# Performance work log

Hardware: AMD Instinct MI355X
Metric: run time of the kernel (lower is better)

Reference implementation:

```python
"""Hybrid decoder trunk: DEPTH layers of a single pre-norm mixer sub-layer with three parallel
causal token mixers (xLSTM mLSTM, FoX forgetting attention, multi-scale causal pooling), merged by
per-channel sigmoid gates (Griffin-style), followed by one output projection and a residual add.
A final RMSNorm closes the trunk.

Input  x: (BATCH, SEQ, D_MODEL) float32
Output  : (BATCH, SEQ, D_MODEL)
"""
import jax, jax.numpy as jnp
from jax import lax
import numpy as np

D_MODEL = 1024
BATCH = 2
SEQ = 8192
DEPTH = 2

ML_HEADS = 4
ML_WIDTH = D_MODEL
ML_HEAD_DIM = ML_WIDTH // ML_HEADS
ML_CHUNK = 64
CONV_WIDTH = 4
FOX_HEADS = 8
FOX_WIDTH = D_MODEL
FOX_HEAD_DIM = FOX_WIDTH // FOX_HEADS
Q_BLOCK = 128
POOL_GROUPS = 4
POOL_WIDTH = D_MODEL
POOL_GROUP_DIM = POOL_WIDTH // POOL_GROUPS
POOL_WINDOWS = (2, 4, 8, 16)
N_BRANCH = 3
EPS = 1e-6

SPLIT_SIZES = ((ML_WIDTH,) * 5 + (ML_HEADS,) * 2 + (FOX_WIDTH,) * 4 + (FOX_HEADS,)
               + (POOL_WIDTH,) * 2 + (N_BRANCH * D_MODEL,))
N_IN = sum(SPLIT_SIZES)
SPLIT_POINTS = tuple(np.cumsum(SPLIT_SIZES)[:-1].tolist())


def rmsnorm(x, g):
    xf = x.astype(jnp.float32)
    r = lax.rsqrt(jnp.mean(xf * xf, axis=-1, keepdims=True) + EPS)
    return (xf * r).astype(x.dtype) * g


def causal_depthwise_conv(x, w):
    K = w.shape[0]
    S = x.shape[1]
    xp = jnp.pad(x, ((0, 0), (K - 1, 0), (0, 0)))
    out = xp[:, 0:S] * w[0]
    for kk in range(1, K):
        out = out + xp[:, kk:kk + S] * w[kk]
    return out


def mlstm_chunkwise(q, k, v, i_pre, f_pre):
    """Stabilised mLSTM, chunkwise-parallel. q,k,v: (B,S,H,dh); i_pre,f_pre: (B,S,H).
    Returns h: (B,S,H,dh) float32 (before output gate)."""
    B, S, H, dh = q.shape
    L = ML_CHUNK
    nc = S // L
    q = q.astype(jnp.float32) * (dh ** -0.5)
    k = k.astype(jnp.float32)
    v = v.astype(jnp.float32)
    log_f = jax.nn.log_sigmoid(f_pre.astype(jnp.float32))
    i_g = i_pre.astype(jnp.float32)

    def to_chunks(a):
        a = a.reshape((B, nc, L, H) + a.shape[3:])
        return jnp.moveaxis(a, (1, 3), (0, 2))

    tri = jnp.tril(jnp.ones((L, L), dtype=bool))

    def step(carry, inp):
        C, n, m = carry
        qc, kc, vc, ic, fc = inp
        b = jnp.cumsum(fc, axis=-1)
        D = b[..., :, None] - b[..., None, :] + ic[..., None, :]
        D = jnp.where(tri, D, -jnp.inf)
        inter = b + m[..., None]
        m_t = jnp.maximum(inter, jnp.max(D, axis=-1))
        w_inter = jnp.exp(inter - m_t)
        P = jnp.exp(D - m_t[..., None]) * jnp.einsum('bhtd,bhsd->bhts', qc, kc)
        num = (w_inter[..., None] * jnp.einsum('bhvk,bhtk->bhtv', C, qc)
               + jnp.einsum('bhts,bhsv->bhtv', P, vc))
        den = w_inter * jnp.einsum('bhk,bhtk->bht', n, qc) + jnp.sum(P, axis=-1)
        h = num / jnp.maximum(jnp.abs(den), jnp.exp(-m_t))[..., None]
        bL = b[..., -1]
        dec = bL[..., None] - b + ic
        m_new = jnp.maximum(bL + m, jnp.max(dec, axis=-1))
        w_s = jnp.exp(dec - m_new[..., None])
        w_old = jnp.exp(bL + m - m_new)
        C_new = w_old[..., None, None] * C + jnp.einsum('bhsv,bhsk->bhvk', vc * w_s[..., None], kc)
        n_new = w_old[..., None] * n + jnp.einsum('bhs,bhsk->bhk', w_s, kc)
        return (C_new, n_new, m_new), h

    init = (jnp.zeros((B, H, dh, dh), jnp.float32),
            jnp.zeros((B, H, dh), jnp.float32),
            jnp.zeros((B, H), jnp.float32))
    _, hs = lax.scan(step, init, (to_chunks(q), to_chunks(k), to_chunks(v),
                                  to_chunks(i_g), to_chunks(log_f)))
    hs = jnp.moveaxis(hs, (0, 2), (1, 3))
    return hs.reshape(B, S, H, dh)


def forgetting_attention(q, k, v, f_pre):
    """FoX causal softmax attention with cumulative log-forget bias, swept in 128-query blocks.
    q,k,v: (B,S,H,dh); f_pre: (B,S,H). Returns (B,S,H,dh)."""
    B, S, H, dh = q.shape
    scale = dh ** -0.5
    q = jnp.moveaxis(q, 2, 1)
    k = jnp.moveaxis(k, 2, 1)
    v = jnp.moveaxis(v, 2, 1)
    F = jnp.moveaxis(jnp.cumsum(jax.nn.log_sigmoid(f_pre.astype(jnp.float32)), axis=1), 2, 1)
    k_pos = jnp.arange(S)

    def block(i):
        start = i * Q_BLOCK
        qb = lax.dynamic_slice_in_dim(q, start, Q_BLOCK, axis=2)
        Fb = lax.dynamic_slice_in_dim(F, start, Q_BLOCK, axis=2)
        s = (jnp.einsum('bhqd,bhkd->bhqk', qb, k).astype(jnp.float32) * scale
             + Fb[..., :, None] - F[..., None, :])
        q_pos = start + jnp.arange(Q_BLOCK)
        s = jnp.where(k_pos[None, :] <= q_pos[:, None], s, -jnp.inf)
        p = jax.nn.softmax(s, axis=-1).astype(v.dtype)
        return jnp.einsum('bhqk,bhkd->bhqd', p, v)

    out = lax.map(block, jnp.arange(S // Q_BLOCK))
    out = jnp.moveaxis(out, 0, 2).reshape(B, H, S, dh)
    return jnp.moveaxis(out, 1, 2)


def multiscale_pool(u, pool_w, pool_scale):
    """Causal multi-scale pooling: group g averages a trailing window POOL_WINDOWS[g]
    (cumulative-sum form) minus the token itself, then a per-group linear map and a
    per-channel scale. u: (B,S,POOL_WIDTH)."""
    B, S, W = u.shape
    uf = u.astype(jnp.float32)
    cs = jnp.concatenate([jnp.zeros((B, 1, W), jnp.float32), jnp.cumsum(uf, axis=1)], axis=1)
    cs = cs.reshape(B, S + 1, POOL_GROUPS, POOL_GROUP_DIM)
    ug = uf.reshape(B, S, POOL_GROUPS, POOL_GROUP_DIM)
    t = jnp.arange(S)[:, None]
    win = jnp.array(POOL_WINDOWS, dtype=jnp.int32)[None, :]
    lo = jnp.maximum(t + 1 - win, 0)
    g_idx = jnp.arange(POOL_GROUPS)[None, :]
    win_sum = cs[:, 1:] - cs[:, lo, g_idx]
    cnt = jnp.minimum(t + 1, win).astype(jnp.float32)
    d = win_sum / cnt[None, :, :, None] - ug
    y = jnp.einsum('bsgc,gcd->bsgd', d, pool_w.astype(jnp.float32)).reshape(B, S, W)
    return (y * pool_scale).astype(u.dtype)


def hybrid_layer(x, norm_g, w_in, conv_w, ml_bi, ml_bf, ml_norm_g, fox_bf,
                 pool_w, pool_scale, w_branch, w_out):
    B, S, _ = x.shape
    h = rmsnorm(x, norm_g)
    proj = jnp.einsum('bsd,dn->bsn', h, w_in)
    (aq, ak, av, ao, az, ai, af, bq, bk, bv, bz, bf, cu, cz, gates) = jnp.split(proj, SPLIT_POINTS, axis=-1)

    qk = jax.nn.silu(causal_depthwise_conv(jnp.concatenate([aq, ak], axis=-1), conv_w))
    aq, ak = jnp.split(qk, 2, axis=-1)
    hA = mlstm_chunkwise(aq.reshape(B, S, ML_HEADS, ML_HEAD_DIM),
                         ak.reshape(B, S, ML_HEADS, ML_HEAD_DIM),
                         av.reshape(B, S, ML_HEADS, ML_HEAD_DIM),
                         ai + ml_bi, af + ml_bf)
    hA = hA * lax.rsqrt(jnp.mean(hA * hA, axis=-1, keepdims=True) + EPS)
    yA = (hA.reshape(B, S, ML_WIDTH).astype(x.dtype) * ml_norm_g
          * jax.nn.sigmoid(ao) * jax.nn.silu(az))

    hB = forgetting_attention(bq.reshape(B, S, FOX_HEADS, FOX_HEAD_DIM),
                              bk.reshape(B, S, FOX_HEADS, FOX_HEAD_DIM),
                              bv.reshape(B, S, FOX_HEADS, FOX_HEAD_DIM),
                              bf + fox_bf)
    yB = hB.reshape(B, S, FOX_WIDTH) * jax.nn.silu(bz)

    yC = multiscale_pool(cu, pool_w, pool_scale) * jax.nn.silu(cz)

    ys = jnp.stack([yA, yB, yC], axis=2)
    yb = jnp.einsum('bsnw,nwd->bsnd', ys, w_branch)
    g = jax.nn.sigmoid(gates.reshape(B, S, N_BRANCH, D_MODEL))
    merged = jnp.sum(g * yb, axis=2)
    return x + jnp.einsum('bsd,de->bse', merged, w_out)


def setup_inputs(seed: int = 0) -> dict:
    key = jax.random.key(seed)
    ks = jax.random.split(key, 16)
    f32 = jnp.float32
    nrm = lambda k, shape: jax.random.normal(k, shape, f32)
    x = nrm(ks[0], (BATCH, SEQ, D_MODEL))
    norm_g = 1.0 + 0.02 * nrm(ks[1], (DEPTH, D_MODEL))
    w_in = nrm(ks[2], (DEPTH, D_MODEL, N_IN)) * D_MODEL ** -0.5
    conv_w = nrm(ks[3], (DEPTH, CONV_WIDTH, 2 * ML_WIDTH)) * CONV_WIDTH ** -0.5
    ml_bi = 0.1 * nrm(ks[4], (DEPTH, ML_HEADS))
    ml_bf = jnp.linspace(3.0, 6.0, ML_HEADS, dtype=f32)[None, :] + 0.1 * nrm(ks[5], (DEPTH, ML_HEADS))
    ml_norm_g = 1.0 + 0.02 * nrm(ks[6], (DEPTH, ML_WIDTH))
    fox_bf = jnp.linspace(0.0, 4.0, FOX_HEADS, dtype=f32)[None, :] + 0.1 * nrm(ks[7], (DEPTH, FOX_HEADS))
    pool_w = nrm(ks[8], (DEPTH, POOL_GROUPS, POOL_GROUP_DIM, POOL_GROUP_DIM)) * POOL_GROUP_DIM ** -0.5
    pool_scale = 1.0 + 0.02 * nrm(ks[9], (DEPTH, POOL_WIDTH))
    w_branch = nrm(ks[10], (DEPTH, N_BRANCH, ML_WIDTH, D_MODEL)) * ML_WIDTH ** -0.5
    w_out = nrm(ks[11], (DEPTH, D_MODEL, D_MODEL)) * D_MODEL ** -0.5
    final_g = 1.0 + 0.02 * nrm(ks[12], (D_MODEL,))
    return {"x": x, "norm_g": norm_g, "w_in": w_in, "conv_w": conv_w, "ml_bi": ml_bi,
            "ml_bf": ml_bf, "ml_norm_g": ml_norm_g, "fox_bf": fox_bf, "pool_w": pool_w,
            "pool_scale": pool_scale, "w_branch": w_branch, "w_out": w_out, "final_g": final_g}


def reference(x, norm_g, w_in, conv_w, ml_bi, ml_bf, ml_norm_g, fox_bf,
              pool_w, pool_scale, w_branch, w_out, final_g):
    for l in range(DEPTH):
        x = hybrid_layer(x, norm_g[l], w_in[l], conv_w[l], ml_bi[l], ml_bf[l], ml_norm_g[l],
                         fox_bf[l], pool_w[l], pool_scale[l], w_branch[l], w_out[l])
    return rmsnorm(x, final_g)
```

## Files before the change

kernel.hip:

```cpp
#include <hip/hip_runtime.h>
#include <hip/hip_cooperative_groups.h>
#include <cstdio>
#include <cstdint>
namespace cg = cooperative_groups;

#ifndef MK_MULTI
#define MK_MULTI 0
#endif

namespace pg8 {
#define PG8_LAS __attribute__((address_space(3)))
typedef unsigned short bf16_t;
typedef short bf16x8 __attribute__((ext_vector_type(8)));
typedef float f32x4 __attribute__((ext_vector_type(4)));
typedef unsigned u32x4 __attribute__((ext_vector_type(4)));
constexpr int BM = 256, BK = 64, HALF = 128, HTB = HALF * BK * 2  , STAGE_BYTES = 8 * HTB, NXCD = 8, WGM = 8;

__host__ __device__ __forceinline__ int lds_byte(int r, int c) { const int st = (r >> 4) * 2 + (c >> 5), rr = r & 15, cc = c & 31, ob = rr * 64 + cc * 2; return st * 1024 + (ob ^ (((ob >> 9) & 1) << 5)); }
__host__ __device__ __forceinline__ void stage_rc(int b, int& R, int& C) { const int st = b / 1024, sb = b % 1024, swz = sb ^ (((sb >> 9) & 1) << 5); R = (st >> 1) * 16 + swz / 64; C = (st & 1) * 32 + (swz % 64) / 2; }
__host__ __device__ __forceinline__ int perm32(int rho) { const int n = rho >> 4, i = rho & 15; return 8 * (i >> 2) + 4 * n + (i & 3); }

struct Unit { int pm, pn, z; };
struct Gemm { const bf16_t* A; const bf16_t* Bt; int lda, ldb, K; };

// ... 116 lines not shown
#undef PG8_BAR
#undef PG8_SCHED
}
}

#ifndef PG8_SP2
#define PG8_SP2 true
#endif
#ifndef PG8_ALIGN
#define PG8_ALIGN true
#endif

using pg8::bf16_t; using pg8::bf16x8; using pg8::f32x4; using pg8::u32x4;
typedef float f32x16 __attribute__((ext_vector_type(16)));
typedef unsigned u32x2 __attribute__((ext_vector_type(2)));
#define LAS __attribute__((address_space(3)))

constexpr int M = 16384, S = 8192, D = 1024, NIN = 14352;
constexpr size_t PLANE = (size_t)M * D * 2;
constexpr float EPS = 1e-6f, LOG2E = 1.4426950408889634f;
constexpr size_t MiB = 1048576;
constexpr size_t OFF_WT1 = 12 * PLANE, OFF_WT1B = OFF_WT1 + 18 * MiB, OFF_WT2 = OFF_WT1B + 10 * MiB, OFF_WT3 = OFF_WT2 + 6 * MiB,
    OFF_HALO = OFF_WT3 + 2 * MiB, OFF_GATES = OFF_HALO + 3 * MiB, OFF_A2 = OFF_GATES + MiB, OFF_M2 = OFF_A2 + 262144, OFF_EM = OFF_M2 + 262144,
    OFF_WK = OFF_EM + 262144, OFF_F2 = OFF_WK + 262144, OFF_MP2 = OFF_F2 + 524288, OFF_NST = OFF_MP2 + 4096, OFF_KN2 = OFF_NST + 65536, OFF_QCTR = OFF_KN2 + 256, OFF_END = OFF_QCTR + 256;
constexpr size_t OFF_CST = OFF_WT1;
constexpr int LDS_BYTES = 143360;
constexpr int NPH = 21;
#ifndef ATTNMASK
#define ATTNMASK 3
#endif
#ifndef PROBE_RPT
#define PROBE_RPT 0
#endif
#ifndef PHMASK
#define PHMASK 0x7ff
#endif

struct Args { const float* in[13]; float* out; unsigned char* ws; int ph_lo, ph_hi, dry, pad; };

__device__ __forceinline__ float bf2f(unsigned b) { return __uint_as_float(b << 16); }
__device__ __forceinline__ float bflo(unsigned w) { return __uint_as_float(w << 16); }
__device__ __forceinline__ float bfhi(unsigned w) { return __uint_as_float(w & 0xffff0000u); }
__device__ __forceinline__ unsigned pk2(float lo, float hi) { return pg8::cvt_pk_bf16(lo, hi); }
__device__ __forceinline__ float wave_sum(float v) {
#pragma unroll
    for (int o = 32; o; o >>= 1) v += __shfl_xor(v, o);
    return v; }
__device__ __forceinline__ float sigm(float x) { return 1.f / (1.f + __expf(-x)); }
__device__ __forceinline__ float silu(float x) { return x / (1.f + __expf(-x)); }
__device__ __forceinline__ float logsig(float x) { return fminf(x, 0.f) - log1pf(expf(-fabsf(x))); }
__device__ __forceinline__ int crow(int r, int hi) { return (r & 3) + 8 * (r >> 2) + 4 * hi; }

struct SchedStd {
    int nM, nN, nwg, G, c, lda, ldb;
    __device__ void init(int nM_, int nN_, int G_, int c_, int lda_, int ldb_) { nM = nM_; nN = nN_; nwg = nM * nN; G = G_; c = c_; lda = lda_; ldb = ldb_; }
    __device__ bool next(int i, pg8::Unit& u) const {
        const long L = (long)i * G + c; if (L >= nwg) return false;
        int wgid = (int)L; { const int q = nwg / 8, r = nwg % 8, xcd = wgid % 8, off = wgid / 8; wgid = (xcd < r ? xcd * (q + 1) : r * (q + 1) + (xcd - r) * q) + off; }
        const int nig = 8 * nN, gid = wgid / nig, fm = gid * 8, gsz = (nM - fm) < 8 ? (nM - fm) : 8;
        u.pm = fm + ((wgid % nig) % gsz); u.pn = (wgid % nig) / gsz; u.z = 0; return true;
    }
    __device__ __forceinline__ size_t a_off(const pg8::Unit& u) const { return (size_t)u.pm * 256 * lda * 2; }
    __device__ __forceinline__ size_t b_off(const pg8::Unit& u) const { return (size_t)u.pn * 256 * ldb * 2; }
    __device__ __forceinline__ void a_ready(const pg8::Unit&) const {}
    __device__ __forceinline__ void done(const pg8::Unit&) const {}
};
struct SchedG2 {
    int G, c;
    __device__ bool next(int i, pg8::Unit& u) const {
        const int t = (i / 3) * G + c; if (t >= 256) return false;
        u.pm = t >> 2; u.pn = t & 3; u.z = i % 3; return true;
    }
    __device__ __forceinline__ size_t a_off(const pg8::Unit& u) const { return (size_t)u.z * PLANE + (size_t)u.pm * 256 * 1024 * 2; }
    __device__ __forceinline__ size_t b_off(const pg8::Unit& u) const { return ((size_t)u.z * 1024 + (size_t)u.pn * 256) * 1024 * 2; }
    __device__ __forceinline__ void a_ready(const pg8::Unit&) const {}
    __device__ __forceinline__ void done(const pg8::Unit&) const {}
};
struct SchedA1 {
    int G, c;
    __device__ bool next(int i, pg8::Unit& u) const { const int L = i * G + c; if (L >= 128) return false; u.pm = 0; u.pn = 0; u.z = L; return true; }
    __device__ __forceinline__ size_t a_off(const pg8::Unit& u) const { const int bh = u.z >> 4, ch = u.z & 15; return ((size_t)((bh >> 2) * 1024 + (bh & 3) * 256) * 8192 + (size_t)ch * 512) * 2; }
    __device__ __forceinline__ size_t b_off(const pg8::Unit& u) const { return a_off(u); }
    __device__ __forceinline__ void a_ready(const pg8::Unit&) const {}
    __device__ __forceinline__ void done(const pg8::Unit&) const {}
};

struct EpiG1 {
    static constexpr bool PERM = true, AFTER_DRAIN = false;
    unsigned char* ws;
    __device__ __forceinline__ void operator()(const f32x4 (&acc)[2][2][4][2], const pg8::Unit& u, int wr, int wc, int fr, int fq) const {
        asm volatile("" : "+v"(fr), "+v"(fq));
        const int p9 = u.pn >> 2;
        const int dpl = (p9 < 2) ? p9 : p9 + 1;
        bf16_t* base = (bf16_t*)(ws + (size_t)dpl * PLANE);
        bf16_t* halo = (bf16_t*)(ws + OFF_HALO);
        const int cc0 = (u.pn & 3) * 256 + wc * 32 + 8 * fq;
        const int row0 = u.pm * 256 + wr * 64 + fr;
        const bool transposed = (p9 == 4 || p9 == 8), hal = (p9 == 2 || p9 == 3);
        const float sc = (p9 == 6) ? (0.08838834764831845f * LOG2E) : 1.f;
#pragma unroll
        for (int ai = 0; ai < 2; ++ai)
#pragma unroll
            for (int m = 0; m < 4; ++m) {
                const int r = row0 + ai * 128 + m * 16;
// ... 10 lines not shown
                        bf16_t* p = base + ((size_t)(b * 1024 + c)) * 8192 + t;
                        p[0] = (bf16_t)(w.x & 0xffff); p[8192] = (bf16_t)(w.x >> 16); p[2 * 8192] = (bf16_t)(w.y & 0xffff); p[3 * 8192] = (bf16_t)(w.y >> 16);
                        p[4 * 8192] = (bf16_t)(w.z & 0xffff); p[5 * 8192] = (bf16_t)(w.z >> 16); p[6 * 8192] = (bf16_t)(w.w & 0xffff); p[7 * 8192] = (bf16_t)(w.w >> 16);
                    }
                }
            }
    }
};
struct EpiPlain {
    static constexpr bool PERM = true, AFTER_DRAIN = false;
    bf16_t* base; int ldc; size_t zstride; int split;
    __device__ __forceinline__ void operator()(const f32x4 (&acc)[2][2][4][2], const pg8::Unit& u, int wr, int wc, int fr, int fq) const {
        asm volatile("" : "+v"(fr), "+v"(fq));
        bf16_t* bp = base + (size_t)u.z * zstride;
        int colt = u.pn * 256;
        if (split) { bp += (size_t)(u.pn >> 2) * (PLANE / 2); colt = (u.pn & 3) * 256; }
        const int cc0 = colt + wc * 32 + 8 * fq, row0 = u.pm * 256 + wr * 64 + fr;
#pragma unroll
        for (int ai = 0; ai < 2; ++ai)
#pragma unroll
            for (int m = 0; m < 4; ++m) {
                bf16_t* rowp = bp + (size_t)(row0 + ai * 128 + m * 16) * ldc + cc0;
#pragma unroll
                for (int bj = 0; bj < 2; ++bj) {
                    const f32x4 v0 = acc[ai][bj][m][0], v1 = acc[ai][bj][m][1];
                    u32x4 w; w.x = pk2(v0[0], v0[1]); w.y = pk2(v0[2], v0[3]); w.z = pk2(v1[0], v1[1]); w.w = pk2(v1[2], v1[3]);
                    *(u32x4*)(rowp + bj * 128) = w;
                }
            }
    }
};
struct EpiG2 {
    static constexpr bool PERM = true, AFTER_DRAIN = false;
    const bf16_t* gates; float* tmp; bf16_t* outp;
    __device__ __forceinline__ void operator()(const f32x4 (&acc)[2][2][4][2], const pg8::Unit& u, int wr, int wc, int fr, int fq) const {
        asm volatile("" : "+v"(fr), "+v"(fq));
        const bf16_t* gp = gates + (size_t)u.z * (PLANE / 2);
        const int cc0 = u.pn * 256 + wc * 32 + 8 * fq, row0 = u.pm * 256 + wr * 64 + fr;
#pragma unroll
        for (int ai = 0; ai < 2; ++ai)
#pragma unroll
            for (int m = 0; m < 4; ++m) {
                const size_t ro = (size_t)(row0 + ai * 128 + m * 16) * 1024 + cc0;
#pragma unroll
                for (int bj = 0; bj < 2; ++bj) {
                    const size_t o = ro + bj * 128;
                    const u32x4 g = *(const u32x4*)(gp + o);
                    f32x4 v0 = acc[ai][bj][m][0], v1 = acc[ai][bj][m][1];
                    v0[0] *= sigm(bflo(g.x)); v0[1] *= sigm(bfhi(g.x)); v0[2] *= sigm(bflo(g.y)); v0[3] *= sigm(bfhi(g.y));
                    v1[0] *= sigm(bflo(g.z)); v1[1] *= sigm(bfhi(g.z)); v1[2] *= sigm(bflo(g.w)); v1[3] *= sigm(bfhi(g.w));
                    if (u.z != 0) { v0 += *(const f32x4*)(tmp + o); v1 += *(const f32x4*)(tmp + o + 4); }
                    if (u.z != 2) { *(f32x4*)(tmp + o) = v0; *(f32x4*)(tmp + o + 4) = v1; }
                    else { u32x4 w; w.x = pk2(v0[0], v0[1]); w.y = pk2(v0[2], v0[3]); w.z = pk2(v1[0], v1[1]); w.w = pk2(v1[2], v1[3]); *(u32x4*)(outp + o) = w; }
                }
            }
    }
};
struct EpiG3 {
    static constexpr bool PERM = true, AFTER_DRAIN = false;
    const float* xin; float* out;
    __device__ __forceinline__ void operator()(const f32x4 (&acc)[2][2][4][2], const pg8::Unit& u, int wr, int wc, int fr, int fq) const {
        asm volatile("" : "+v"(fr), "+v"(fq));
        const int cc0 = u.pn * 256 + wc * 32 + 8 * fq, row0 = u.pm * 256 + wr * 64 + fr;
#pragma unroll
        for (int ai = 0; ai < 2; ++ai)
#pragma unroll
            for (int m = 0; m < 4; ++m) {
                const size_t ro = (size_t)(row0 + ai * 128 + m * 16) * 1024 + cc0;
#pragma unroll
                for (int bj = 0; bj < 2; ++bj) {
                    const size_t o = ro + bj * 128;
                    const f32x4 x0 = *(const f32x4*)(xin + o), x1 = *(const f32x4*)(xin + o + 4);
                    *(f32x4*)(out + o) = x0 + acc[ai][bj][m][0]; *(f32x4*)(out + o + 4) = x1 + acc[ai][bj][m][1];
                }
            }
    }
};

__device__ __forceinline__ int g1_srccol(int p) {
    switch (p) { case 0: return 4096; case 1: return 8200; case 2: return 0; case 3: return 1024; case 4: return 2048; case 5: return 3072; case 6: return 5128; case 7: return 6152; default: return 7176; } }

__device__ __forceinline__ void transpose_tile(const float* __restrict__ src, int pitch, bf16_t* __restrict__ dst, LAS float* scr, int tid) {
#pragma unroll
    for (int i = 0; i < 2; ++i) { const int r = (tid >> 4) + 32 * i, c4 = tid & 15; const f32x4 v = *(const f32x4*)(src + (size_t)r * pitch + c4 * 4);
        scr[r * 65 + c4 * 4 + 0] = v[0]; scr[r * 65 + c4 * 4 + 1] = v[1]; scr[r * 65 + c4 * 4 + 2] = v[2]; scr[r * 65 + c4 * 4 + 3] = v[3]; }
    __syncthreads();
    { const int n = tid >> 3, kc = tid & 7; float v[8];
#pragma unroll
      for (int j = 0; j < 8; ++j) v[j] = scr[(kc * 8 + j) * 65 + n];
      u32x4 w; w.x = pk2(v[0], v[1]); w.y = pk2(v[2], v[3]); w.z = pk2(v[4], v[5]); w.w = pk2(v[6], v[7]);
      *(u32x4*)(dst + (size_t)n * 1024 + kc * 8) = w; }
    __syncthreads();
}

__device__ __forceinline__ void phase_prep(const Args& a, int l, LAS unsigned char* lds, int tid) {
    unsigned char* ws = a.ws;
    const float* w_in = a.in[2] + (size_t)l * D * NIN;
    const float* w_br = a.in[10] + (size_t)l * 3 * D * D;
    const float* w_out = a.in[11] + (size_t)l * D * D;
    const float* pool_w = a.in[8] + (size_t)l * 4 * 256 * 256;
    const float* pool_s = a.in[9] + (size_t)l * D;
    LAS float* scr = (LAS float*)lds;
    for (int base = blockIdx.x * 4; base < 17 * 256; base += gridDim.x * 4) {
        f32x4 tv[4][2];
#pragma unroll
        for (int q = 0; q < 4; ++q) {
            const int it = base + q, id = it >> 8, nt = (it & 255) >> 4, kt = it & 15;
            const float* src; int pitch;
// ... 141 lines not shown
        for (int i = 0; i < 16; ++i) { const size_t row = (size_t)b * S + tid * 16 + i; const float F = Fs[tid * 16 + i] + pre; const float av = gates[row * 16 + h] + bi - F;
            Fs[tid * 16 + i] = F; As[tid * 16 + i] = av; mx = fmaxf(mx, av); }
        const float pm = block_excl_scan_max(mx, sm + 16, tid);
        float Mrun = fmaxf(pm, 0.f);
#pragma unroll 2
        for (int i = 0; i < 16; ++i) { Mrun = fmaxf(Mrun, As[tid * 16 + i]); Ms[tid * 16 + i] = Mrun; }
        __syncthreads();
        if ((tid & 31) == 31) sm[32 + (tid >> 5)] = Mrun;
        __syncthreads();
        const float Mend = sm[32 + (tid >> 5)];
        float* A2 = (float*)(ws + OFF_A2) + (size_t)bx * S + tid * 16; float* M2 = (float*)(ws + OFF_M2) + (size_t)bx * S + tid * 16;
        float* EM = (float*)(ws + OFF_EM) + (size_t)bx * S + tid * 16; float* WK = (float*)(ws + OFF_WK) + (size_t)bx * S + tid * 16;
#pragma unroll 2
        for (int i = 0; i < 16; ++i) { const float av = As[tid * 16 + i], Mv = Ms[tid * 16 + i], F = Fs[tid * 16 + i];
            A2[i] = av * LOG2E; M2[i] = Mv * LOG2E; EM[i] = expf(-(F + Mv)); WK[i] = expf(av - Mend); }
        float* MP = (float*)(ws + OFF_MP2) + bx * 32;
        if (tid == 0) MP[0] = 0.f;
        if (tid < 16) MP[tid + 1] = sm[32 + tid] * LOG2E;
        __syncthreads();
    } else if (bx < 24) {
        const int bh = bx - 8, b = bh >> 3, h = bh & 7; const float bfv = a.in[7][l * 8 + h];
        float run = 0.f;
#pragma unroll 2
        for (int i = 0; i < 16; ++i) { const size_t row = (size_t)b * S + tid * 16 + i; run += logsig(gates[row * 16 + 8 + h] + bfv); Fs[tid * 16 + i] = run; }
        const float pre = block_excl_scan_add(run, sm, tid);
        float* F2 = (float*)(ws + OFF_F2) + (size_t)bh * S + tid * 16;
#pragma unroll 2
        for (int i = 0; i < 16; ++i) F2[i] = (Fs[tid * 16 + i] + pre) * LOG2E;
        __syncthreads();
    }
}

__device__ __forceinline__ void phase_conv(const Args& a, int l, LAS unsigned char* lds, int tid) {
    unsigned char* ws = a.ws;
    const float* cw = a.in[3] + (size_t)l * 4 * 2048;
    const bf16_t* halo = (const bf16_t*)(ws + OFF_HALO);
    const float* WK = (const float*)(ws + OFF_WK);
    LAS float* raw = (LAS float*)lds;
    LAS float* tb = raw + 67 * 65 + 3;
    const int r = tid >> 3, c8 = (tid & 7) * 8;
    u32x4 pv = (u32x4){0u, 0u, 0u, 0u}, ph = (u32x4){0u, 0u, 0u, 0u};
    auto issue = [&](int it) {
        const int tt = it >> 5, cs = it & 31;
        const bf16_t* pl = (const bf16_t*)(ws + (size_t)((cs >= 16) ? 4 : 3) * PLANE);
        pv = *(const u32x4*)(pl + (size_t)(tt * 64 + r) * 1024 + (cs & 15) * 64 + c8);
        if (tid < 24 && (tt & 127) != 0) ph = *(const u32x4*)(halo + ((size_t)(tt - 1) * 3 + (tid >> 3)) * 2048 + cs * 64 + c8);
        else ph = (u32x4){0u, 0u, 0u, 0u};
    };
    if (blockIdx.x < 256 * 32) issue(blockIdx.x);
    for (int it = blockIdx.x; it < 256 * 32; it += gridDim.x) {
        const int tt = it >> 5, cs = it & 31;
        const bool isk = cs >= 16;
        bf16_t* pl = (bf16_t*)(ws + (size_t)(isk ? 4 : 3) * PLANE);
        const int c0 = (cs & 15) * 64;
        { const u32x4 v = pv; LAS float* d = raw + (r + 3) * 65 + c8;
          d[0] = bflo(v.x); d[1] = bfhi(v.x); d[2] = bflo(v.y); d[3] = bfhi(v.y); d[4] = bflo(v.z); d[5] = bfhi(v.z); d[6] = bflo(v.w); d[7] = bfhi(v.w); }
        if (tid < 24) { const u32x4 v = ph; LAS float* d = raw + (tid >> 3) * 65 + c8;
            d[0] = bflo(v.x); d[1] = bfhi(v.x); d[2] = bflo(v.y); d[3] = bfhi(v.y); d[4] = bflo(v.z); d[5] = bfhi(v.z); d[6] = bflo(v.w); d[7] = bfhi(v.w); }
        __syncthreads();
        if (it + (int)gridDim.x < 256 * 32) issue(it + gridDim.x);
        float o[8];
        { const int gc = cs * 64 + c8;
#pragma unroll
          for (int j = 0; j < 8; ++j) { float s = 0.f;
#pragma unroll
              for (int kk = 0; kk < 4; ++kk) s += cw[kk * 2048 + gc + j] * raw[(r + kk) * 65 + c8 + j];
              o[j] = silu(s); } }
        if (!isk) {
#pragma unroll
            for (int j = 0; j < 8; ++j) o[j] *= 0.0625f;
        }
        { u32x4 w; w.x = pk2(o[0], o[1]); w.y = pk2(o[2], o[3]); w.z = pk2(o[4], o[5]); w.w = pk2(o[6], o[7]);
          *(u32x4*)(pl + (size_t)(tt * 64 + r) * 1024 + c0 + c8) = w; }
        if (isk) {
            const int b = tt >> 7, t0 = (tt & 127) * 64, hh = c0 >> 8;
            const float wk = WK[(size_t)(b * 4 + hh) * S + t0 + r];
#pragma unroll
            for (int j = 0; j < 8; ++j) tb[(c8 + j) * 65 + r] = o[j] * wk;
            __syncthreads();
            const int c = tid >> 3, t8 = (tid & 7) * 8;
            float v[8];
#pragma unroll
            for (int j = 0; j < 8; ++j) v[j] = tb[c * 65 + t8 + j];
            u32x4 w; w.x = pk2(v[0], v[1]); w.y = pk2(v[2], v[3]); w.z = pk2(v[4], v[5]); w.w = pk2(v[6], v[7]);
            *(u32x4*)((bf16_t*)(ws + 11 * PLANE) + (size_t)(b * 1024 + c0 + c) * 8192 + t0 + t8) = w;
        }
        __syncthreads();
    }
    {
        LAS unsigned* smx = (LAS unsigned*)lds;
        if (tid < 16) smx[tid] = 0u;
        __syncthreads();
        const int wid = tid >> 6, lane = tid & 63;
        const bf16_t* bk = (const bf16_t*)(ws + 8 * PLANE);
        float m0 = 0.f, m1 = 0.f;
        for (int rowb_ = blockIdx.x * 8 + wid; rowb_ < M; rowb_ += gridDim.x * 32) {
          u32x4 kv[4][2];
#pragma unroll
          for (int u = 0; u < 4; ++u) { const int row = rowb_ + u * gridDim.x * 8; if (row < M) { kv[u][0] = *(const u32x4*)(bk + (size_t)row * 1024 + lane * 16); kv[u][1] = *(const u32x4*)(bk + (size_t)row * 1024 + lane * 16 + 8); } else { kv[u][0] = (u32x4){0u,0u,0u,0u}; kv[u][1] = (u32x4){0u,0u,0u,0u}; } }
#pragma unroll
          for (int u = 0; u < 4; ++u) {
            const int row = rowb_ + u * gridDim.x * 8; if (row >= M) continue;
            const u32x4 v0 = kv[u][0], v1 = kv[u][1];
            float s = bflo(v0.x) * bflo(v0.x) + bfhi(v0.x) * bfhi(v0.x) + bflo(v0.y) * bflo(v0.y) + bfhi(v0.y) * bfhi(v0.y) + bflo(v0.z) * bflo(v0.z) + bfhi(v0.z) * bfhi(v0.z) + bflo(v0.w) * bflo(v0.w) + bfhi(v0.w) * bfhi(v0.w)
                    + bflo(v1.x) * bflo(v1.x) + bfhi(v1.x) * bfhi(v1.x) + bflo(v1.y) * bflo(v1.y) + bfhi(v1.y) * bfhi(v1.y) + bflo(v1.z) * bflo(v1.z) + bfhi(v1.z) * bfhi(v1.z) + bflo(v1.w) * bflo(v1.w) + bfhi(v1.w) * bfhi(v1.w);
            s += __shfl_xor(s, 1); s += __shfl_xor(s, 2); s += __shfl_xor(s, 4);
            if (row < S) m0 = fmaxf(m0, s); else m1 = fmaxf(m1, s);
          }
        }
        if ((lane & 7) == 0) { __hip_atomic_fetch_max((unsigned*)(smx + (lane >> 3)), __float_as_uint(m0), __ATOMIC_RELAXED, __HIP_MEMORY_SCOPE_WORKGROUP); __hip_atomic_fetch_max((unsigned*)(smx + 8 + (lane >> 3)), __float_as_uint(m1), __ATOMIC_RELAXED, __HIP_MEMORY_SCOPE_WORKGROUP); }
        __syncthreads();
        if (tid < 16) __hip_atomic_fetch_max((unsigned*)(ws + OFF_KN2) + tid, smx[tid], __ATOMIC_RELAXED, __HIP_MEMORY_SCOPE_AGENT);
        __syncthreads();
    }
}

__device__ __forceinline__ void phase_statescan(const Args& a, int tid) {
    unsigned char* ws = a.ws;
    const float* MP = (const float*)(ws + OFF_MP2);
    bf16_t* Cst = (bf16_t*)(ws + OFF_CST);
    for (int grp = blockIdx.x * 512 + tid; grp < 8 * 16384; grp += gridDim.x * 512) {
        const int bh = grp >> 14, e = (grp & 16383) * 4;
        u32x2 dv[16];
#pragma unroll
        for (int c = 0; c < 16; ++c) dv[c] = *(const u32x2*)(Cst + ((size_t)(bh * 16 + c) * 65536 + e));
        float C0 = 0.f, C1 = 0.f, C2 = 0.f, C3 = 0.f;
#pragma unroll
        for (int c = 0; c < 16; ++c) {
            u32x2 w; w.x = pk2(C0, C1); w.y = pk2(C2, C3); *(u32x2*)(Cst + ((size_t)(bh * 16 + c) * 65536 + e)) = w;
            const float dec = exp2f(MP[bh * 32 + c] - MP[bh * 32 + c + 1]);
            C0 = dec * C0 + bflo(dv[c].x); C1 = dec * C1 + bfhi(dv[c].x); C2 = dec * C2 + bflo(dv[c].y); C3 = dec * C3 + bfhi(dv[c].y);
        }
    }
    const int wid = tid >> 6, lane = tid & 63;
    bf16_t* nst = (bf16_t*)(ws + OFF_NST);
    for (int gwv = blockIdx.x * 8 + wid; gwv < 2048; gwv += gridDim.x * 8) {
        const int bh = gwv >> 8, k = gwv & 255;
        const bf16_t* row = (const bf16_t*)(ws + 11 * PLANE) + (size_t)((bh >> 2) * 1024 + (bh & 3) * 256 + k) * 8192;
        float n = 0.f;
        u32x4 nv[16];
#pragma unroll
        for (int c = 0; c < 16; ++c) nv[c] = *(const u32x4*)(row + c * 512 + lane * 8);
#pragma unroll
        for (int c = 0; c < 16; ++c) {
            const u32x4 v = nv[c];
            float s = bflo(v.x) + bfhi(v.x) + bflo(v.y) + bfhi(v.y) + bflo(v.z) + bfhi(v.z) + bflo(v.w) + bfhi(v.w);
            s = wave_sum(s);
            if (lane == 0) nst[(size_t)(bh * 16 + c) * 256 + k] = (bf16_t)(pk2(n, n) & 0xffff);
            const float dec = exp2f(MP[bh * 32 + c] - MP[bh * 32 + c + 1]);
            n = dec * n + s;
        }
    }
}

#define MFMA32(a, b, c) __builtin_amdgcn_mfma_f32_32x32x16_bf16(a, b, c, 0, 0, 0)
template <int MODE>
__device__ __forceinline__ void attn_unit(const Args& a, int l, int b, int h, int qb, LAS unsigned char* lds, int tid, const bool dry = false) {
    constexpr int DH = MODE ? 256 : 128, KS = DH / 16, QROWS = MODE ? 128 : 256, VROWS = DH, KP = DH * 2 + 16, VP = 136;
    constexpr int KCH = 64 * DH / 8 / 512, VCH = VROWS * 8 / 512;
    unsigned char* ws = a.ws;
    const int wid = __builtin_amdgcn_readfirstlane(tid >> 6), lane = tid & 63, l32 = lane & 31, hi = lane >> 5;
    const int rg = MODE ? (wid & 3) : wid, vh = MODE ? (wid >> 2) : 0;
// ... 193 lines not shown
        const float em = ((const float*)(ws + OFF_EM))[(size_t)bh * S + tq];
        const float invd = 1.f / fmaxf(fabsf(den), em);
        float ssq = 0.f;
#pragma unroll
        for (int vb = 0; vb < 4; ++vb)
#pragma unroll
            for (int i = 0; i < 16; ++i) { O[vb][i] *= invd; ssq += O[vb][i] * O[vb][i]; }
        ssq += __shfl_xor(ssq, 32);
        if (hi == 0) red[(vh * 4 + rg) * 32 + l32] = ssq;
        __syncthreads();
        const float tot = red[rg * 32 + l32] + red[(4 + rg) * 32 + l32];
        const float rs = rsqrtf(tot * (1.f / 256.f) + EPS);
        const float* ng = a.in[6] + (size_t)l * D + h * 256 + vh * 128;
        bf16_t* az = (bf16_t*)(ws) + rowoff + h * 256 + vh * 128;
        const bf16_t* ao = (const bf16_t*)(ws + 6 * PLANE) + rowoff + h * 256 + vh * 128;
#pragma unroll
        for (int vb = 0; vb < 4; ++vb)
#pragma unroll
            for (int i4 = 0; i4 < 4; ++i4) {
                const int v = vb * 32 + 8 * i4 + 4 * hi;
                const u32x2 z = *(const u32x2*)(az + v), o = *(const u32x2*)(ao + v);
                const f32x4 g = *(const f32x4*)(ng + v);
                u32x2 w;
                w.x = pk2(O[vb][i4 * 4 + 0] * rs * g[0] * sigm(bflo(o.x)) * silu(bflo(z.x)), O[vb][i4 * 4 + 1] * rs * g[1] * sigm(bfhi(o.x)) * silu(bfhi(z.x)));
                w.y = pk2(O[vb][i4 * 4 + 2] * rs * g[2] * sigm(bflo(o.y)) * silu(bflo(z.y)), O[vb][i4 * 4 + 3] * rs * g[3] * sigm(bfhi(o.y)) * silu(bfhi(z.y)));
                if (!dry) *(u32x2*)(az + v) = w;
            }
    }
}

__device__ __forceinline__ void phase_attn(const Args& a, int l, LAS unsigned char* lds, int tid, const bool dry = false) {
    LAS int* slot = (LAS int*)(lds + LDS_BYTES - 16);
    unsigned* ctr = (unsigned*)(a.ws + OFF_QCTR) + (dry ? 2 : 0);
    if (ATTNMASK & 1) {
        for (;;) {
            __syncthreads();
            if (tid == 0) *slot = (int)__hip_atomic_fetch_add(ctr, 1u, __ATOMIC_RELAXED, __HIP_MEMORY_SCOPE_AGENT);
            __syncthreads();
            const int idx = *slot;
            if (idx >= 512) break;
            const int h = 7 - (idx >> 6), r = idx & 63;
            attn_unit<0>(a, l, r & 1, h, 31 - (r >> 1), lds, tid, dry);
        }
    }
    __syncthreads();
    if (ATTNMASK & 2) {
        int t2 = tid; asm volatile("" : "+v"(t2));
        for (;;) {
            __syncthreads();
            if (t2 == 0) *slot = (int)__hip_atomic_fetch_add(ctr + 1, 1u, __ATOMIC_RELAXED, __HIP_MEMORY_SCOPE_AGENT);
            __syncthreads();
            const int idx = *slot;
            if (idx >= 512) break;
            const int qm = 3 - (idx >> 7), r = idx & 127, bh = r & 7, ch = r >> 3;
            attn_unit<1>(a, l, bh >> 2, bh & 3, ch * 4 + qm, lds, t2, dry);
        }
    }
    __syncthreads();
}

__device__ __forceinline__ void phase_pool(const Args& a, int tid) {
    unsigned char* ws = a.ws;
    const bf16_t* cu = (const bf16_t*)(ws + 3 * PLANE); bf16_t* cz = (bf16_t*)(ws + 2 * PLANE);
    for (int idx = blockIdx.x * 512 + tid; idx < M * 128; idx += gridDim.x * 512) {
        const int r = idx >> 7, c = (idx & 127) * 8, g = c >> 8, W = 2 << g, t = r & 8191, cnt = (t + 1 < W) ? t + 1 : W;
        float s[8], cur[8];
#pragma unroll
        for (int j = 0; j < 8; ++j) s[j] = 0.f;
        u32x4 wv[16];
#pragma unroll
        for (int k = 0; k < 16; ++k) wv[k] = (k < cnt) ? *(const u32x4*)(cu + (size_t)(r - k) * 1024 + c) : (u32x4){0u, 0u, 0u, 0u};
#pragma unroll
        for (int k = 0; k < 16; ++k) {
            const u32x4 v = wv[k];
            const float f[8] = {bflo(v.x), bfhi(v.x), bflo(v.y), bfhi(v.y), bflo(v.z), bfhi(v.z), bflo(v.w), bfhi(v.w)};
#pragma unroll
            for (int j = 0; j < 8; ++j) { s[j] += f[j]; if (k == 0) cur[j] = f[j]; }
        }
        const float ic = 1.f / (float)cnt;
        const u32x4 z = *(const u32x4*)(cz + (size_t)r * 1024 + c);
        const float zf[8] = {bflo(z.x), bfhi(z.x), bflo(z.y), bfhi(z.y), bflo(z.z), bfhi(z.z), bflo(z.w), bfhi(z.w)};
        float o[8];
#pragma unroll
        for (int j = 0; j < 8; ++j) o[j] = (s[j] * ic - cur[j]) * silu(zf[j]);
        u32x4 w; w.x = pk2(o[0], o[1]); w.y = pk2(o[2], o[3]); w.z = pk2(o[4], o[5]); w.w = pk2(o[6], o[7]);
        *(u32x4*)(cz + (size_t)r * 1024 + c) = w;
    }
}

__device__ __forceinline__ void phase_final(const Args& a, int tid) {
    const float* fg = a.in[12]; float* out = a.out;
    const int wid = tid >> 6, lane = tid & 63;
    f32x4 gg[4];
#pragma unroll
    for (int j = 0; j < 4; ++j) gg[j] = *(const f32x4*)(fg + j * 256 + lane * 4);
    for (int row = blockIdx.x * 8 + wid; row < M; row += gridDim.x * 8) {
        f32x4 xv[4]; float ss = 0.f;
#pragma unroll
        for (int j = 0; j < 4; ++j) { xv[j] = *(const f32x4*)(out + (size_t)row * D + j * 256 + lane * 4); ss += xv[j][0] * xv[j][0] + xv[j][1] * xv[j][1] + xv[j][2] * xv[j][2] + xv[j][3] * xv[j][3]; }
        ss = wave_sum(ss);
        const float r = rsqrtf(ss * (1.f / 1024.f) + EPS);
#pragma unroll
        for (int j = 0; j < 4; ++j) *(f32x4*)(out + (size_t)row * D + j * 256 + lane * 4) = (xv[j] * r) * gg[j];
    }
}

__global__ void __launch_bounds__(512) mega(Args a0) {
    extern __shared__ __attribute__((aligned(16))) unsigned char lds_raw[];
    LAS unsigned char* lds = (LAS unsigned char*)lds_raw;
    for (int ph = a0.ph_lo; ph < a0.ph_hi; ++ph) {
        Args a = a0; asm volatile("" : "+s"(a.ws), "+s"(a.out));
        unsigned char* ws = a.ws; int G = gridDim.x, cb = blockIdx.x; asm volatile("" : "+s"(G), "+s"(cb));
        int tid = threadIdx.x; asm volatile("" : "+v"(tid));
        const int l = ph / 10, k = (ph == 20) ? 10 : ph % 10;
        if (k == 0 && (PHMASK & 1)) phase_prep(a, l, lds, tid);
        else if (k == 1 && (PHMASK >> 1 & 1)) {
            phase_scans(a, l, lds, tid);
            pg8::Gemm g{(const bf16_t*)(ws + 10 * PLANE), (const bf16_t*)(ws + OFF_WT1), 1024, 1024, 1024};
            SchedStd Sd; Sd.init(64, 36, G, cb, 1024, 1024);
            EpiG1 E{ws};
            pg8::gemm_phase<EpiG1, SchedStd, true, true>(lds, g, Sd, E, tid);
        }
        else if (k == 2 && (PHMASK >> 2 & 1)) phase_conv(a, l, lds, tid);
        else if (k == 3 && (PHMASK >> 3 & 1)) {
            pg8::Gemm g{(const bf16_t*)(ws + 5 * PLANE), (const bf16_t*)(ws + 11 * PLANE), 8192, 8192, 512};
            SchedA1 Sd{G, cb};
            EpiPlain E{(bf16_t*)(ws + OFF_CST), 256, (size_t)65536, 0};
            pg8::gemm_phase<EpiPlain, SchedA1, true, true>(lds, g, Sd, E, tid);
        }
        else if (k == 4 && (PHMASK >> 4 & 1)) phase_statescan(a, tid);
        else if (k == 5 && (PHMASK >> 5 & 1)) phase_attn(a, l, lds, tid, PROBE_RPT ? (a.dry != 0) : false);
        else if (k == 6 && (PHMASK >> 6 & 1)) {
            pg8::Gemm g{(const bf16_t*)(ws + 10 * PLANE), (const bf16_t*)(ws + OFF_WT1B), 1024, 1024, 1024};
            SchedStd Sd; Sd.init(64, 20, G, cb, 1024, 1024);
            EpiPlain E{(bf16_t*)(ws + 2 * PLANE), 1024, (size_t)0, 1};
            pg8::gemm_phase<EpiPlain, SchedStd, true, true>(lds, g, Sd, E, tid);
        }
        else if (k == 7 && (PHMASK >> 7 & 1)) phase_pool(a, tid);
        else if (k == 8 && (PHMASK >> 8 & 1)) {
            pg8::Gemm g{(const bf16_t*)(ws), (const bf16_t*)(ws + OFF_WT2), 1024, 1024, 1024};
            SchedG2 Sd{G, cb};
            EpiG2 E{(const bf16_t*)(ws + 4 * PLANE), (float*)(ws + 7 * PLANE), (bf16_t*)(ws + 9 * PLANE)};
            pg8::gemm_phase<EpiG2, SchedG2, true, true>(lds, g, Sd, E, tid);
        }
        else if (k == 9 && (PHMASK >> 9 & 1)) {
            pg8::Gemm g{(const bf16_t*)(ws + 9 * PLANE), (const bf16_t*)(ws + OFF_WT3), 1024, 1024, 1024};
            SchedStd Sd; Sd.init(64, 4, G, cb, 1024, 1024);
            EpiG3 E{(l == 0) ? a.in[0] : a.out, a.out};
            pg8::gemm_phase<EpiG3, SchedStd, true, true>(lds, g, Sd, E, tid);
        }
        else if (k == 10 && (PHMASK >> 10 & 1)) phase_final(a, tid);
        if (ph + 1 < a0.ph_hi) { __syncthreads(); cg::this_grid().sync(); }
    }
}

extern "C" void kernel_launch(void* const* d_in, const int* in_sizes, int n_in, void* d_out, int out_size, void* d_ws, size_t ws_size, hipStream_t stream) {
    static int grid_blocks = 0;
    if (!grid_blocks) {
        hipFuncSetAttribute((const void*)mega, hipFuncAttributeMaxDynamicSharedMemorySize, LDS_BYTES);
        int dev = 0, cus = 0, per_cu = 0;
        hipGetDevice(&dev);
        hipDeviceGetAttribute(&cus, hipDeviceAttributeMultiprocessorCount, dev);
        hipOccupancyMaxActiveBlocksPerMultiprocessor(&per_cu, mega, 512, LDS_BYTES);
        if (per_cu < 1) per_cu = 1;
        grid_blocks = cus * per_cu; if (grid_blocks > 256) grid_blocks = 256;
    }
    if (ws_size < OFF_END) { fprintf(stderr, "workspace too small: %zu < %zu\n", ws_size, (size_t)OFF_END); return; }
    Args a{};
    for (int i = 0; i < 13; ++i) a.in[i] = (const float*)d_in[i];
    a.out = (float*)d_out; a.ws = (unsigned char*)d_ws;
#if MK_MULTI
    for (int ph = 0; ph < NPH; ++ph) {
        const int k = (ph == 20) ? 10 : ph % 10;
        const int reps = ((PROBE_RPT >> k) & 1) ? 2 : 1;
        for (int rep = 0; rep < reps; ++rep) { a.ph_lo = ph; a.ph_hi = ph + 1; a.dry = (k == 5 && reps == 2 && rep == 0) ? 1 : 0;
            hipLaunchKernelGGL(mega, dim3(grid_blocks), dim3(512), LDS_BYTES, stream, a); }
    }
#else
    a.ph_lo = 0; a.ph_hi = NPH;
    void* args[] = {&a};
    hipError_t e = hipLaunchCooperativeKernel((void*)mega, dim3(grid_blocks), dim3(512), args, LDS_BYTES, stream);
    if (e != hipSuccess) fprintf(stderr, "cooperative launch failed: %s (grid %d)\n", hipGetErrorString(e), grid_blocks);
#endif
}
```

Measured before the change: 3.058 ms.

## Store branch accumulator in bf16, batch epilogue loads, reuse pool window across rows

The gated branch-merge GEMM epilogue now keeps its running sum in a bf16 buffer instead of fp32, halving that temporary's traffic. Its gate and partial-sum loads are issued in batches before the math so memory latency overlaps, and the residual epilogue gets the same batching. The tile schedule for that GEMM is remapped to spread row tiles across XCDs. The pooling phase now computes four consecutive rows per thread from one shared 19-row window to cut redundant loads. Probe dry-run switches are also added to several phases. Rounding the partial sum to bf16 adds precision loss.

```diff
diff --git a/kernel.hip b/kernel.hip
--- a/kernel.hip
+++ b/kernel.hip
@@ -172,6 +172,9 @@
 #ifndef PROBE_RPT
 #define PROBE_RPT 0
 #endif
+#ifndef PROBE_DRYMASK
+#define PROBE_DRYMASK 3
+#endif
 #ifndef PHMASK
 #define PHMASK 0x7ff
 #endif
@@ -209,7 +212,7 @@
     int G, c;
     __device__ bool next(int i, pg8::Unit& u) const {
         const int t = (i / 3) * G + c; if (t >= 256) return false;
-        u.pm = t >> 2; u.pn = t & 3; u.z = i % 3; return true;
+        const int x = t & 7, q = t >> 3; u.pm = x * 8 + (q >> 2); u.pn = q & 3; u.z = i % 3; return true;
     }
     __device__ __forceinline__ size_t a_off(const pg8::Unit& u) const { return (size_t)u.z * PLANE + (size_t)u.pm * 256 * 1024 * 2; }
     __device__ __forceinline__ size_t b_off(const pg8::Unit& u) const { return ((size_t)u.z * 1024 + (size_t)u.pn * 256) * 1024 * 2; }
@@ -286,28 +289,31 @@
 };
 struct EpiG2 {
     static constexpr bool PERM = true, AFTER_DRAIN = false;
-    const bf16_t* gates; float* tmp; bf16_t* outp;
+    const bf16_t* gates; bf16_t* tmp; bf16_t* outp;
     __device__ __forceinline__ void operator()(const f32x4 (&acc)[2][2][4][2], const pg8::Unit& u, int wr, int wc, int fr, int fq) const {
         asm volatile("" : "+v"(fr), "+v"(fq));
         const bf16_t* gp = gates + (size_t)u.z * (PLANE / 2);
+        bf16_t* dst = (u.z == 2) ? outp : tmp;
         const int cc0 = u.pn * 256 + wc * 32 + 8 * fq, row0 = u.pm * 256 + wr * 64 + fr;
 #pragma unroll
-        for (int ai = 0; ai < 2; ++ai)
-#pragma unroll
-            for (int m = 0; m < 4; ++m) {
-                const size_t ro = (size_t)(row0 + ai * 128 + m * 16) * 1024 + cc0;
-#pragma unroll
-                for (int bj = 0; bj < 2; ++bj) {
-                    const size_t o = ro + bj * 128;
-                    const u32x4 g = *(const u32x4*)(gp + o);
+        for (int ai = 0; ai < 2; ++ai) {
+            u32x4 gv[4][2], tv[4][2];
+#pragma unroll
+            for (int m = 0; m < 4; ++m)
+#pragma unroll
+                for (int bj = 0; bj < 2; ++bj) { const size_t o = (size_t)(row0 + ai * 128 + m * 16) * 1024 + cc0 + bj * 128;
+                    gv[m][bj] = *(const u32x4*)(gp + o); tv[m][bj] = (u.z != 0) ? *(const u32x4*)(tmp + o) : (u32x4){0u, 0u, 0u, 0u}; }
+#pragma unroll
+            for (int m = 0; m < 4; ++m)
+#pragma unroll
+                for (int bj = 0; bj < 2; ++bj) { const size_t o = (size_t)(row0 + ai * 128 + m * 16) * 1024 + cc0 + bj * 128;
+                    const u32x4 g = gv[m][bj], p = tv[m][bj];
                     f32x4 v0 = acc[ai][bj][m][0], v1 = acc[ai][bj][m][1];
-                    v0[0] *= sigm(bflo(g.x)); v0[1] *= sigm(bfhi(g.x)); v0[2] *= sigm(bflo(g.y)); v0[3] *= sigm(bfhi(g.y));
-                    v1[0] *= sigm(bflo(g.z)); v1[1] *= sigm(bfhi(g.z)); v1[2] *= sigm(bflo(g.w)); v1[3] *= sigm(bfhi(g.w));
-                    if (u.z != 0) { v0 += *(const f32x4*)(tmp + o); v1 += *(const f32x4*)(tmp + o + 4); }
-                    if (u.z != 2) { *(f32x4*)(tmp + o) = v0; *(f32x4*)(tmp + o + 4) = v1; }
-                    else { u32x4 w; w.x = pk2(v0[0], v0[1]); w.y = pk2(v0[2], v0[3]); w.z = pk2(v1[0], v1[1]); w.w = pk2(v1[2], v1[3]); *(u32x4*)(outp + o) = w; }
-                }
-            }
+                    v0[0] = v0[0] * sigm(bflo(g.x)) + bflo(p.x); v0[1] = v0[1] * sigm(bfhi(g.x)) + bfhi(p.x); v0[2] = v0[2] * sigm(bflo(g.y)) + bflo(p.y); v0[3] = v0[3] * sigm(bfhi(g.y)) + bfhi(p.y);
+                    v1[0] = v1[0] * sigm(bflo(g.z)) + bflo(p.z); v1[1] = v1[1] * sigm(bfhi(g.z)) + bfhi(p.z); v1[2] = v1[2] * sigm(bflo(g.w)) + bflo(p.w); v1[3] = v1[3] * sigm(bfhi(g.w)) + bfhi(p.w);
+                    u32x4 w; w.x = pk2(v0[0], v0[1]); w.y = pk2(v0[2], v0[3]); w.z = pk2(v1[0], v1[1]); w.w = pk2(v1[2], v1[3]);
+                    *(u32x4*)(dst + o) = w; }
+        }
     }
 };
 struct EpiG3 {
@@ -317,17 +323,18 @@
         asm volatile("" : "+v"(fr), "+v"(fq));
         const int cc0 = u.pn * 256 + wc * 32 + 8 * fq, row0 = u.pm * 256 + wr * 64 + fr;
 #pragma unroll
-        for (int ai = 0; ai < 2; ++ai)
-#pragma unroll
-            for (int m = 0; m < 4; ++m) {
-                const size_t ro = (size_t)(row0 + ai * 128 + m * 16) * 1024 + cc0;
-#pragma unroll
-                for (int bj = 0; bj < 2; ++bj) {
-                    const size_t o = ro + bj * 128;
-                    const f32x4 x0 = *(const f32x4*)(xin + o), x1 = *(const f32x4*)(xin + o + 4);
-                    *(f32x4*)(out + o) = x0 + acc[ai][bj][m][0]; *(f32x4*)(out + o + 4) = x1 + acc[ai][bj][m][1];
-                }
-            }
+        for (int ai = 0; ai < 2; ++ai) {
+            f32x4 xv[4][2][2];
+#pragma unroll
+            for (int m = 0; m < 4; ++m)
+#pragma unroll
+                for (int bj = 0; bj < 2; ++bj) { const size_t o = (size_t)(row0 + ai * 128 + m * 16) * 1024 + cc0 + bj * 128; xv[m][bj][0] = *(const f32x4*)(xin + o); xv[m][bj][1] = *(const f32x4*)(xin + o + 4); }
+#pragma unroll
+            for (int m = 0; m < 4; ++m)
+#pragma unroll
+                for (int bj = 0; bj < 2; ++bj) { const size_t o = (size_t)(row0 + ai * 128 + m * 16) * 1024 + cc0 + bj * 128;
+                    *(f32x4*)(out + o) = xv[m][bj][0] + acc[ai][bj][m][0]; *(f32x4*)(out + o + 4) = xv[m][bj][1] + acc[ai][bj][m][1]; }
+        }
     }
 };
 
@@ -535,6 +542,7 @@
 }
 
 __device__ __forceinline__ void phase_conv(const Args& a, int l, LAS unsigned char* lds, int tid) {
+    const bool dry = PROBE_RPT ? (a.dry != 0) : false;
     unsigned char* ws = a.ws;
     const float* cw = a.in[3] + (size_t)l * 4 * 2048;
     const bf16_t* halo = (const bf16_t*)(ws + OFF_HALO);
@@ -574,7 +582,7 @@
             for (int j = 0; j < 8; ++j) o[j] *= 0.0625f;
         }
         { u32x4 w; w.x = pk2(o[0], o[1]); w.y = pk2(o[2], o[3]); w.z = pk2(o[4], o[5]); w.w = pk2(o[6], o[7]);
-          *(u32x4*)(pl + (size_t)(tt * 64 + r) * 1024 + c0 + c8) = w; }
+          if (!dry) *(u32x4*)(pl + (size_t)(tt * 64 + r) * 1024 + c0 + c8) = w; }
         if (isk) {
             const int b = tt >> 7, t0 = (tt & 127) * 64, hh = c0 >> 8;
             const float wk = WK[(size_t)(b * 4 + hh) * S + t0 + r];
@@ -586,7 +594,7 @@
 #pragma unroll
             for (int j = 0; j < 8; ++j) v[j] = tb[c * 65 + t8 + j];
             u32x4 w; w.x = pk2(v[0], v[1]); w.y = pk2(v[2], v[3]); w.z = pk2(v[4], v[5]); w.w = pk2(v[6], v[7]);
-            *(u32x4*)((bf16_t*)(ws + 11 * PLANE) + (size_t)(b * 1024 + c0 + c) * 8192 + t0 + t8) = w;
+            if (!dry) *(u32x4*)((bf16_t*)(ws + 11 * PLANE) + (size_t)(b * 1024 + c0 + c) * 8192 + t0 + t8) = w;
         }
         __syncthreads();
     }
@@ -619,6 +627,7 @@
 }
 
 __device__ __forceinline__ void phase_statescan(const Args& a, int tid) {
+    const bool dry = PROBE_RPT ? (a.dry != 0) : false;
     unsigned char* ws = a.ws;
     const float* MP = (const float*)(ws + OFF_MP2);
     bf16_t* Cst = (bf16_t*)(ws + OFF_CST);
@@ -630,7 +639,7 @@
         float C0 = 0.f, C1 = 0.f, C2 = 0.f, C3 = 0.f;
 #pragma unroll
         for (int c = 0; c < 16; ++c) {
-            u32x2 w; w.x = pk2(C0, C1); w.y = pk2(C2, C3); *(u32x2*)(Cst + ((size_t)(bh * 16 + c) * 65536 + e)) = w;
+            u32x2 w; w.x = pk2(C0, C1); w.y = pk2(C2, C3); if (!dry) *(u32x2*)(Cst + ((size_t)(bh * 16 + c) * 65536 + e)) = w;
             const float dec = exp2f(MP[bh * 32 + c] - MP[bh * 32 + c + 1]);
             C0 = dec * C0 + bflo(dv[c].x); C1 = dec * C1 + bfhi(dv[c].x); C2 = dec * C2 + bflo(dv[c].y); C3 = dec * C3 + bfhi(dv[c].y);
         }
@@ -890,7 +899,7 @@
 __device__ __forceinline__ void phase_attn(const Args& a, int l, LAS unsigned char* lds, int tid, const bool dry = false) {
     LAS int* slot = (LAS int*)(lds + LDS_BYTES - 16);
     unsigned* ctr = (unsigned*)(a.ws + OFF_QCTR) + (dry ? 2 : 0);
-    if (ATTNMASK & 1) {
+    if ((ATTNMASK & 1) && (!dry || (PROBE_DRYMASK & 1))) {
         for (;;) {
             __syncthreads();
             if (tid == 0) *slot = (int)__hip_atomic_fetch_add(ctr, 1u, __ATOMIC_RELAXED, __HIP_MEMORY_SCOPE_AGENT);
@@ -902,7 +911,7 @@
         }
     }
     __syncthreads();
-    if (ATTNMASK & 2) {
+    if ((ATTNMASK & 2) && (!dry || (PROBE_DRYMASK & 2))) {
         int t2 = tid; asm volatile("" : "+v"(t2));
         for (;;) {
             __syncthreads();
@@ -918,31 +927,35 @@
 }
 
 __device__ __forceinline__ void phase_pool(const Args& a, int tid) {
+    const bool dry = PROBE_RPT ? (a.dry != 0) : false;
     unsigned char* ws = a.ws;
     const bf16_t* cu = (const bf16_t*)(ws + 3 * PLANE); bf16_t* cz = (bf16_t*)(ws + 2 * PLANE);
-    for (int idx = blockIdx.x * 512 + tid; idx < M * 128; idx += gridDim.x * 512) {
-        const int r = idx >> 7, c = (idx & 127) * 8, g = c >> 8, W = 2 << g, t = r & 8191, cnt = (t + 1 < W) ? t + 1 : W;
-        float s[8], cur[8];
-#pragma unroll
-        for (int j = 0; j < 8; ++j) s[j] = 0.f;
-        u32x4 wv[16];
-#pragma unroll
-        for (int k = 0; k < 16; ++k) wv[k] = (k < cnt) ? *(const u32x4*)(cu + (size_t)(r - k) * 1024 + c) : (u32x4){0u, 0u, 0u, 0u};
-#pragma unroll
-        for (int k = 0; k < 16; ++k) {
-            const u32x4 v = wv[k];
-            const float f[8] = {bflo(v.x), bfhi(v.x), bflo(v.y), bfhi(v.y), bflo(v.z), bfhi(v.z), bflo(v.w), bfhi(v.w)};
-#pragma unroll
-            for (int j = 0; j < 8; ++j) { s[j] += f[j]; if (k == 0) cur[j] = f[j]; }
-        }
-        const float ic = 1.f / (float)cnt;
-        const u32x4 z = *(const u32x4*)(cz + (size_t)r * 1024 + c);
-        const float zf[8] = {bflo(z.x), bfhi(z.x), bflo(z.y), bfhi(z.y), bflo(z.z), bfhi(z.z), bflo(z.w), bfhi(z.w)};
-        float o[8];
-#pragma unroll
-        for (int j = 0; j < 8; ++j) o[j] = (s[j] * ic - cur[j]) * silu(zf[j]);
-        u32x4 w; w.x = pk2(o[0], o[1]); w.y = pk2(o[2], o[3]); w.z = pk2(o[4], o[5]); w.w = pk2(o[6], o[7]);
-        *(u32x4*)(cz + (size_t)r * 1024 + c) = w;
+    for (int idx = blockIdx.x * 512 + tid; idx < (M / 4) * 128; idx += gridDim.x * 512) {
+        const int r0 = (idx >> 7) * 4, c = (idx & 127) * 8, g = c >> 8, W = 2 << g, t0 = r0 & 8191;
+        u32x4 xv[19], zv[4];
+#pragma unroll
+        for (int i = 0; i < 19; ++i) { const int dt = i - 15; xv[i] = (dt >= 1 - W && t0 + dt >= 0) ? *(const u32x4*)(cu + (size_t)(r0 + dt) * 1024 + c) : (u32x4){0u, 0u, 0u, 0u}; }
+#pragma unroll
+        for (int q = 0; q < 4; ++q) zv[q] = *(const u32x4*)(cz + (size_t)(r0 + q) * 1024 + c);
+#pragma unroll
+        for (int q = 0; q < 4; ++q) {
+            const int t = t0 + q, cnt = (t + 1 < W) ? t + 1 : W;
+            float s[8];
+#pragma unroll
+            for (int j = 0; j < 8; ++j) s[j] = 0.f;
+#pragma unroll
+            for (int k = 0; k < 16; ++k) { if (k < cnt) { const u32x4 v = xv[15 + q - k];
+                s[0] += bflo(v.x); s[1] += bfhi(v.x); s[2] += bflo(v.y); s[3] += bfhi(v.y); s[4] += bflo(v.z); s[5] += bfhi(v.z); s[6] += bflo(v.w); s[7] += bfhi(v.w); } }
+            const float ic = 1.f / (float)cnt;
+            const u32x4 cv = xv[15 + q], z = zv[q];
+            const float cur[8] = {bflo(cv.x), bfhi(cv.x), bflo(cv.y), bfhi(cv.y), bflo(cv.z), bfhi(cv.z), bflo(cv.w), bfhi(cv.w)};
+            const float zf[8] = {bflo(z.x), bfhi(z.x), bflo(z.y), bfhi(z.y), bflo(z.z), bfhi(z.z), bflo(z.w), bfhi(z.w)};
+            float o[8];
+#pragma unroll
+            for (int j = 0; j < 8; ++j) o[j] = (s[j] * ic - cur[j]) * silu(zf[j]);
+            u32x4 w; w.x = pk2(o[0], o[1]); w.y = pk2(o[2], o[3]); w.z = pk2(o[4], o[5]); w.w = pk2(o[6], o[7]);
+            if (!dry) *(u32x4*)(cz + (size_t)(r0 + q) * 1024 + c) = w;
+        }
     }
 }
 
@@ -998,7 +1011,7 @@
         else if (k == 8 && (PHMASK >> 8 & 1)) {
             pg8::Gemm g{(const bf16_t*)(ws), (const bf16_t*)(ws + OFF_WT2), 1024, 1024, 1024};
             SchedG2 Sd{G, cb};
-            EpiG2 E{(const bf16_t*)(ws + 4 * PLANE), (float*)(ws + 7 * PLANE), (bf16_t*)(ws + 9 * PLANE)};
+            EpiG2 E{(const bf16_t*)(ws + 4 * PLANE), (bf16_t*)(ws + 7 * PLANE), (bf16_t*)(ws + 9 * PLANE)};
             pg8::gemm_phase<EpiG2, SchedG2, true, true>(lds, g, Sd, E, tid);
         }
         else if (k == 9 && (PHMASK >> 9 & 1)) {
@@ -1031,7 +1044,7 @@
     for (int ph = 0; ph < NPH; ++ph) {
         const int k = (ph == 20) ? 10 : ph % 10;
         const int reps = ((PROBE_RPT >> k) & 1) ? 2 : 1;
-        for (int rep = 0; rep < reps; ++rep) { a.ph_lo = ph; a.ph_hi = ph + 1; a.dry = (k == 5 && reps == 2 && rep == 0) ? 1 : 0;
+        for (int rep = 0; rep < reps; ++rep) { a.ph_lo = ph; a.ph_hi = ph + 1; a.dry = (reps == 2 && rep == 0) ? 1 : 0;
             hipLaunchKernelGGL(mega, dim3(grid_blocks), dim3(512), LDS_BYTES, stream, a); }
     }
 #else
```

After: 2.935 ms. -4.0%, faster.
